# Kernel tuning notes

Hardware: AMD Instinct MI355X
Metric: run time of the kernel (lower is better)

Reference implementation:

```python
import jax
import jax.numpy as jnp
from jax import lax

D_MODEL = 1024
BATCH = 8
SEQ = 2048
DEPTH = 4
DEC_BATCH = 32
DEC_SEQ = 4
PAST_LEN = 16384
PAGE_SIZE = 128

N_A_LAYERS = DEPTH // 2
N_B_LAYERS = DEPTH - N_A_LAYERS
POOL_WINDOWS = (2, 4, 8, 16)
N_POOL_GROUPS = len(POOL_WINDOWS)
POOL_WIDTH = D_MODEL
POOL_GROUP = POOL_WIDTH // N_POOL_GROUPS
POOL_BUF = max(POOL_WINDOWS) - 1
MLA_HEADS = 8
QK_NOPE = 128
QK_ROPE = 64
V_HEAD = 128
KV_RANK = 256
Q_RANK = 384
MLA_WIDTH = MLA_HEADS * V_HEAD
MLA_SCALE = (QK_NOPE + QK_ROPE) ** -0.5
ROPE_THETA = 10000.0
Q_BLOCK = 128
MEM_TOKENS = 256
MEM_HEADS = 4
MEM_HEAD_DIM = 128
MEM_WIDTH = MEM_HEADS * MEM_HEAD_DIM
MEM_SCALE = MEM_HEAD_DIM ** -0.5
IN_A = 2 * POOL_WIDTH + 2 * MEM_WIDTH
IN_B = Q_RANK + MLA_WIDTH + 2 * MEM_WIDTH
OUT_W = POOL_WIDTH + MEM_WIDTH
EPS = 1e-6


def rmsnorm(x, g):
    xf = x.astype(jnp.float32)
    y = xf * lax.rsqrt(jnp.mean(xf * xf, axis=-1, keepdims=True) + EPS)
    return (y * g.astype(jnp.float32)).astype(x.dtype)


def rope(x, pos):
    half = x.shape[-1] // 2
    inv = ROPE_THETA ** (-jnp.arange(half, dtype=jnp.float32) / half)
    ang = pos.astype(jnp.float32)[:, None] * inv[None, :]
    cos = jnp.cos(ang)[None, :, None, :]
    sin = jnp.sin(ang)[None, :, None, :]
    xf = x.astype(jnp.float32)
    x1, x2 = xf[..., :half], xf[..., half:]
    return jnp.concatenate([x1 * cos - x2 * sin, x1 * sin + x2 * cos], axis=-1).astype(x.dtype)


def pool_mix(u_ext, pos, w_grp, scale):
    B = u_ext.shape[0]
    T = pos.shape[0]
    uf = u_ext.astype(jnp.float32)
    cs = jnp.concatenate([jnp.zeros((B, 1, POOL_WIDTH), jnp.float32), jnp.cumsum(uf, axis=1)], axis=1)
    end = cs[:, POOL_BUF + 1:]
    cur = uf[:, POOL_BUF:]
    groups = []
    for g, w in enumerate(POOL_WINDOWS):
        c0, c1 = g * POOL_GROUP, (g + 1) * POOL_GROUP
        start = cs[:, POOL_BUF + 1 - w: POOL_BUF + 1 - w + T, c0:c1]
        cnt = jnp.minimum(pos + 1, w).astype(jnp.float32)[None, :, None]
        groups.append((end[..., c0:c1] - start) / cnt - cur[..., c0:c1])
    pooled = jnp.stack(groups, axis=2)
    mixed = jnp.einsum('btgc,gcd->btgd', pooled, w_grp.astype(jnp.float32))
    return (mixed.reshape(B, T, POOL_WIDTH) * scale.astype(jnp.float32)).astype(u_ext.dtype)


def mem_project(mem, g, w):
    B, M, _ = mem.shape
    return (rmsnorm(mem, g) @ w).reshape(B, M, MEM_HEADS, MEM_HEAD_DIM)


def mem_attend(q, mk, mv):
    B, T = q.shape[0], q.shape[1]
    s = jnp.einsum('bthd,bmhd->bhtm', q, mk).astype(jnp.float32) * MEM_SCALE
    p = jax.nn.softmax(s, axis=-1).astype(mv.dtype)
    return jnp.einsum('bhtm,bmhd->bthd', p, mv).reshape(B, T, MEM_WIDTH)


def shared_latent_kv(x, pos, g_kv_in, w_kv_down, g_kv_latent):
    kv = rmsnorm(x, g_kv_in) @ w_kv_down
    ckv = rmsnorm(kv[..., :KV_RANK], g_kv_latent)
    krope = rope(kv[..., KV_RANK:][:, :, None, :], pos)[:, :, 0, :]
    return ckv, krope


def mla_attend(q_lat, q_rope, ckv, krope, qpos, kpos):
    s = (jnp.einsum('bthc,bsc->bhts', q_lat, ckv).astype(jnp.float32)
         + jnp.einsum('bthr,bsr->bhts', q_rope, krope).astype(jnp.float32)) * MLA_SCALE
    mask = kpos[None, :] <= qpos[:, None]
    s = jnp.where(mask[None, None], s, -1e30)
    p = jax.nn.softmax(s, axis=-1).astype(ckv.dtype)
    return jnp.einsum('bhts,bsc->bthc', p, ckv)


def mla_mix(c_q, pos, ckv, krope, g_q, w_q_up, w_k_up, w_v_up):
    B, T, _ = c_q.shape
    q = (rmsnorm(c_q, g_q) @ w_q_up).reshape(B, T, MLA_HEADS, QK_NOPE + QK_ROPE)
    q_rope = rope(q[..., QK_NOPE:], pos)
    q_lat = jnp.einsum('bthd,chd->bthc', q[..., :QK_NOPE], w_k_up)
    kpos = jnp.arange(ckv.shape[1], dtype=jnp.int32)
    if T >= Q_BLOCK and T % Q_BLOCK == 0:
        nb = T // Q_BLOCK
        ql = q_lat.reshape(B, nb, Q_BLOCK, MLA_HEADS, KV_RANK).swapaxes(0, 1)
        qr = q_rope.reshape(B, nb, Q_BLOCK, MLA_HEADS, QK_ROPE).swapaxes(0, 1)
        qp = pos.reshape(nb, Q_BLOCK)
        o = lax.map(lambda a: mla_attend(a[0], a[1], ckv, krope, a[2], kpos), (ql, qr, qp))
        o_lat = o.swapaxes(0, 1).reshape(B, T, MLA_HEADS, KV_RANK)
    else:
        o_lat = mla_attend(q_lat, q_rope, ckv, krope, pos, kpos)
    return jnp.einsum('bthc,chd->bthd', o_lat, w_v_up).reshape(B, T, MLA_WIDTH)


def trunk(x, pos, pool_prev, ckv_past, krope_past, mem_k, mem_v,
          g_norm, w_in_a, w_pool_grp, pool_scale, w_in_b, g_q_latent, w_q_up,
          g_kv_in, w_kv_down, g_kv_latent, w_k_up, w_v_up, w_out, g_final):
    B, T, _ = x.shape
    pool_new = []
    ckv_new = krope_new = ckv_all = krope_all = None
    for l in range(DEPTH):
        if l == N_A_LAYERS:
            ckv_new, krope_new = shared_latent_kv(x, pos, g_kv_in, w_kv_down, g_kv_latent)
            if ckv_past is None:
                ckv_all, krope_all = ckv_new, krope_new
            else:
                ckv_all = jnp.concatenate([ckv_past, ckv_new], axis=1)
                krope_all = jnp.concatenate([krope_past, krope_new], axis=1)
        h = rmsnorm(x, g_norm[l])
        if l < N_A_LAYERS:
            z = h @ w_in_a[l]
            u, gate_t, q_m, gate_m = jnp.split(z, [POOL_WIDTH, 2 * POOL_WIDTH, 2 * POOL_WIDTH + MEM_WIDTH], axis=-1)
            prev = jnp.zeros((B, POOL_BUF, POOL_WIDTH), u.dtype) if pool_prev is None else pool_prev[l]
            u_ext = jnp.concatenate([prev, u], axis=1)
            pool_new.append(u_ext[:, -POOL_BUF:])
            tok = pool_mix(u_ext, pos, w_pool_grp[l], pool_scale[l])
        else:
            j = l - N_A_LAYERS
            z = h @ w_in_b[j]
            c_q, gate_t, q_m, gate_m = jnp.split(z, [Q_RANK, Q_RANK + MLA_WIDTH, Q_RANK + MLA_WIDTH + MEM_WIDTH], axis=-1)
            tok = mla_mix(c_q, pos, ckv_all, krope_all, g_q_latent[j], w_q_up[j], w_k_up, w_v_up)
        mem_o = mem_attend(q_m.reshape(B, T, MEM_HEADS, MEM_HEAD_DIM), mem_k[l], mem_v[l])
        mixed = jnp.concatenate([tok * jax.nn.silu(gate_t), mem_o * jax.nn.silu(gate_m)], axis=-1)
        x = x + mixed @ w_out[l]
    return rmsnorm(x, g_final), jnp.stack(pool_new, axis=0), ckv_new, krope_new


def setup_inputs(seed: int = 0) -> dict:
    key = jax.random.key(seed)
    ks = jax.random.split(key, 32)
    f32 = jnp.float32

    def nrm(k, shape, scale=1.0):
        return jax.random.normal(k, shape, f32) * scale

    def gain(k, shape):
        return 1.0 + 0.02 * jax.random.normal(k, shape, f32)

    n_pages = PAST_LEN // PAGE_SIZE
    n_used = DEC_BATCH * n_pages
    n_pool = n_used + max(1, n_used // 4)
    page_table = jax.random.permutation(ks[7], n_pool)[:n_used].reshape(DEC_BATCH, n_pages).astype(jnp.int32)
    return {
        'x_prompt': nrm(ks[0], (BATCH, SEQ, D_MODEL)),
        'x_sample': nrm(ks[1], (DEC_BATCH, DEC_SEQ, D_MODEL)),
        'state_pool': nrm(ks[2], (N_A_LAYERS, DEC_BATCH, POOL_BUF, POOL_WIDTH)),
        'cache_ckv': nrm(ks[3], (n_pool, PAGE_SIZE, KV_RANK)),
        'cache_krope': nrm(ks[4], (n_pool, PAGE_SIZE, QK_ROPE)),
        'cache_mem_k': nrm(ks[5], (DEPTH, DEC_BATCH, MEM_TOKENS, MEM_HEADS, MEM_HEAD_DIM)),
        'cache_mem_v': nrm(ks[6], (DEPTH, DEC_BATCH, MEM_TOKENS, MEM_HEADS, MEM_HEAD_DIM)),
        'page_table': page_table,
        'mem_prompt': nrm(ks[8], (BATCH, MEM_TOKENS, D_MODEL)),
        'g_norm': gain(ks[9], (DEPTH, D_MODEL)),
        'w_in_a': nrm(ks[10], (N_A_LAYERS, D_MODEL, IN_A), D_MODEL ** -0.5),
        'w_pool_grp': nrm(ks[11], (N_A_LAYERS, N_POOL_GROUPS, POOL_GROUP, POOL_GROUP), POOL_GROUP ** -0.5),
        'pool_scale': gain(ks[12], (N_A_LAYERS, POOL_WIDTH)),
        'w_in_b': nrm(ks[13], (N_B_LAYERS, D_MODEL, IN_B), D_MODEL ** -0.5),
        'g_q_latent': gain(ks[14], (N_B_LAYERS, Q_RANK)),
        'w_q_up': nrm(ks[15], (N_B_LAYERS, Q_RANK, MLA_HEADS * (QK_NOPE + QK_ROPE)), Q_RANK ** -0.5),
        'g_kv_in': gain(ks[16], (D_MODEL,)),
        'w_kv_down': nrm(ks[17], (D_MODEL, KV_RANK + QK_ROPE), D_MODEL ** -0.5),
        'g_kv_latent': gain(ks[18], (KV_RANK,)),
        'w_k_up': nrm(ks[19], (KV_RANK, MLA_HEADS, QK_NOPE), KV_RANK ** -0.5),
        'w_v_up': nrm(ks[20], (KV_RANK, MLA_HEADS, V_HEAD), KV_RANK ** -0.5),
        'g_mem': gain(ks[21], (DEPTH, D_MODEL)),
        'w_mem_k': nrm(ks[22], (DEPTH, D_MODEL, MEM_WIDTH), D_MODEL ** -0.5),
        'w_mem_v': nrm(ks[23], (DEPTH, D_MODEL, MEM_WIDTH), D_MODEL ** -0.5),
        'w_out': nrm(ks[24], (DEPTH, OUT_W, D_MODEL), OUT_W ** -0.5),
        'g_final': gain(ks[25], (D_MODEL,)),
    }


def reference(x_prompt, x_sample, state_pool, cache_ckv, cache_krope, cache_mem_k, cache_mem_v,
              page_table, mem_prompt, g_norm, w_in_a, w_pool_grp, pool_scale, w_in_b, g_q_latent,
              w_q_up, g_kv_in, w_kv_down, g_kv_latent, w_k_up, w_v_up, g_mem, w_mem_k, w_mem_v,
              w_out, g_final):
    weights = (g_norm, w_in_a, w_pool_grp, pool_scale, w_in_b, g_q_latent, w_q_up,
               g_kv_in, w_kv_down, g_kv_latent, w_k_up, w_v_up, w_out, g_final)
    pos_p = jnp.arange(x_prompt.shape[1], dtype=jnp.int32)
    mem_k_p = jnp.stack([mem_project(mem_prompt, g_mem[l], w_mem_k[l]) for l in range(DEPTH)], axis=0)
    mem_v_p = jnp.stack([mem_project(mem_prompt, g_mem[l], w_mem_v[l]) for l in range(DEPTH)], axis=0)
    y_p, pool_p, ckv_p, krope_p = trunk(x_prompt, pos_p, None, None, None, mem_k_p, mem_v_p, *weights)
    db, n_pages = page_table.shape
    past = n_pages * cache_ckv.shape[1]
    ckv_past = cache_ckv[page_table].reshape(db, past, KV_RANK)
    krope_past = cache_krope[page_table].reshape(db, past, QK_ROPE)
    pos_s = past + jnp.arange(x_sample.shape[1], dtype=jnp.int32)
    y_s, pool_s, ckv_s, krope_s = trunk(x_sample, pos_s, state_pool, ckv_past, krope_past,
                                        cache_mem_k, cache_mem_v, *weights)
    return (y_p, y_s, pool_p, pool_s, ckv_p, krope_p, ckv_s, krope_s, mem_k_p, mem_v_p)
```

## Files before the change

kernel.hip:

```cpp
#include <hip/hip_runtime.h>
#include <cstdio>
#include <cstdint>

#define LAS __attribute__((address_space(3)))
typedef unsigned char uchar;
typedef unsigned short bf16_t;
typedef short bf16x8 __attribute__((ext_vector_type(8)));
typedef short s16x4 __attribute__((ext_vector_type(4)));
typedef float f32x2 __attribute__((ext_vector_type(2)));
typedef float f32x4 __attribute__((ext_vector_type(4)));
typedef float f32x16 __attribute__((ext_vector_type(16)));
typedef unsigned u32x2 __attribute__((ext_vector_type(2)));
typedef unsigned u32x4 __attribute__((ext_vector_type(4)));

constexpr int DM = 1024, PB = 8, PT = 2048, PM = PB * PT, SB = 32, ST = 4, SM = SB * ST, RP = 16640;
constexpr int KVR = 256, ROPE = 64, NOPE = 128, QRANK = 384, MLAH = 8, QHD = 192, QW = MLAH * QHD;
constexpr int MEMT = 256, MEMH = 4, MEMW = 512;
constexpr int INA = 3072, INB = 2432, OUTW = 1536, LDZ = 3072, NB2 = 2816, NB3 = 2560;
constexpr int NPAGES = 128, PAGE = 128, PAST = 16384, POOLBUF = 15;
constexpr float EPS = 1e-6f;
constexpr int ZA_U = 0, ZA_GT = 1024, ZA_QM = 2048, ZA_GM = 2560;
constexpr int ZB_CQ = 0, ZB_KR = 384, ZB_GT = 512, ZB_QM = 1536, ZB_GM = 2048, ZB_KV = 2560;

constexpr size_t O_YP = 0, O_YS = O_YP + (size_t)PM * DM, O_PSP = O_YS + (size_t)SM * DM, O_PSS = O_PSP + (size_t)2 * PB * 15 * DM, O_CKVP = O_PSS + (size_t)2 * SB * 15 * DM,
// ... 468 lines not shown
        for (int a = 0; a < 2; ++a) {
            const u32x4 w1 = *(const u32x4*)(Qw + 128 + 16 * a), w2 = *(const u32x4*)(Qw + 160 + 16 * a); float x1[8], x2[8], o1[8], o2[8]; unpack8(w1, x1); unpack8(w2, x2);
            const f32x2* tb = ropeq + (size_t)(wid * QBLK + r32) * 32 + 16 * a + 8 * hi;
#pragma unroll
            for (int j = 0; j < 8; ++j) { const f32x2 cs = tb[j]; o1[j] = x1[j] * cs.x - x2[j] * cs.y; o2[j] = x1[j] * cs.y + x2[j] * cs.x; }
            *(LAS u32x4*)(qrl + a * 1024) = pack8(o1); *(LAS u32x4*)(qrl + (2 + a) * 1024) = pack8(o2);
        }
    }
    const int sr = tid >> 4, sc = (tid & 15) * 8, vst0 = v_st(sr, sc), vst1 = v_st(32 + sr, sc);
    const int krow = tid >> 3, kcc = (tid & 7) * 8;
    const int vb0 = (int)(unsigned)(uintptr_t)V_lds + v_rd_base(lane);
    struct { bf16x8 vs0, vs1, ks0, ks1, kr; } sr_[SD];
#define SLOAD(i, k0) do { sr_[i].vs0 = *(const bf16x8*)(Vh + (size_t)((k0) + sr) * LDK + sc); sr_[i].vs1 = *(const bf16x8*)(Vh + (size_t)((k0) + 32 + sr) * LDK + sc); \
    sr_[i].ks0 = *(const bf16x8*)(Kh + (size_t)((k0) + sr) * LDK + sc); sr_[i].ks1 = *(const bf16x8*)(Kh + (size_t)((k0) + 32 + sr) * LDK + sc); \
    if constexpr (DQK == 192) sr_[i].kr = *(const bf16x8*)(Krp + (size_t)((k0) + krow) * 64 + kcc); } while (0)
#define SWRITE(b, i) do { *(LAS bf16x8*)(V_lds + (b) * SHM_V + vst0) = sr_[i].vs0; *(LAS bf16x8*)(V_lds + (b) * SHM_V + vst1) = sr_[i].vs1; const int kc = sc * 2; \
    *(LAS bf16x8*)(K_lds + (b) * SHM_K + KSWZ(sr, kc)) = sr_[i].ks0; *(LAS bf16x8*)(K_lds + (b) * SHM_K + KSWZ(32 + sr, kc)) = sr_[i].ks1; \
    if constexpr (DQK == 192) *(LAS bf16x8*)(Kr_lds + (b) * SHM_KR + KRSWZ(krow, kcc * 2)) = sr_[i].kr; } while (0)
#define SWAIT() do { if constexpr (SD == 2) { if constexpr (DQK == 192) asm volatile("s_waitcnt vmcnt(5)" ::: "memory"); else asm volatile("s_waitcnt vmcnt(4)" ::: "memory"); } \
    else asm volatile("s_waitcnt vmcnt(0)" ::: "memory"); } while (0)
#define RESC(a) do { if (__any((a) < 1.f)) { if (hi == 0) al_l[r32] = (a); asm volatile("s_waitcnt lgkmcnt(0)" ::: "memory"); \
    _Pragma("unroll") for (int d = 0; d < 4; ++d) _Pragma("unroll") for (int r = 0; r < 16; ++r) o[d][r] *= al_l[crow(r, hi)]; } } while (0)
#define MASK(P0, P1, tile) do { if constexpr (CAUSAL) { if ((tile) >= diag0) causal_mask(P0, P1, (tile) - diag0, wid * QBLK + r32, hi); } } while (0)
    f32x16 pA0, pA1, pB0, pB1; float mnA, mnB, alA, alB; bf16x8 pa0, pa1, pa2, pa3;
    constexpr int SE = 0, SO = SD - 1;
    SLOAD(SE, 0); asm volatile("s_waitcnt vmcnt(0)" ::: "memory"); SWRITE(0, SE); __syncthreads();
    qkt<DQK>(pA0, pA1, K_lds, Kr_lds, qr, qrl, r32, hi); MASK(pA0, pA1, 0); partialSM<DQK>(pA0, pA1, m_reg, mnA, alA);
    SLOAD(SO, KVBLK); if constexpr (SD == 2) { if (2 < NT) SLOAD(SE, 2 * KVBLK); }
    SWAIT(); SWRITE(1, SO); __syncthreads();
    for (int j = 1; j + 1 < NT; j += 2) {
        SBAR(); qkt<DQK>(pB0, pB1, K_lds + SHM_K, Kr_lds + SHM_KR, qr, qrl, r32, hi); MASK(pB0, pB1, j);
        finishSM(pA0, pA1, alA, l_reg, pa0, pa1, pa2, pa3); SBAR();
        SLOAD(SO, (j + SD) * KVBLK); SBAR();
        pv_d0(o, vb0, pa0, pa1, pa2, pa3); partialSM<DQK>(pB0, pB1, m_reg, mnB, alB);
        __syncthreads(); SWAIT(); SWRITE(0, SE);
        RESC(alB); __syncthreads();
        SBAR(); qkt<DQK>(pA0, pA1, K_lds, Kr_lds, qr, qrl, r32, hi); MASK(pA0, pA1, j + 1);
        finishSM(pB0, pB1, alB, l_reg, pa0, pa1, pa2, pa3); SBAR();
        if (SD == 1 || j + 3 < NT) SLOAD(SE, (j + 1 + SD) * KVBLK); SBAR();
        pv_d0(o, vb0 + SHM_V, pa0, pa1, pa2, pa3); partialSM<DQK>(pA0, pA1, m_reg, mnA, alA);
        __syncthreads(); SWAIT(); SWRITE(1, SO);
        RESC(alA); __syncthreads();
    }
    SBAR(); qkt<DQK>(pB0, pB1, K_lds + SHM_K, Kr_lds + SHM_KR, qr, qrl, r32, hi); MASK(pB0, pB1, NT - 1);
    finishSM(pA0, pA1, alA, l_reg, pa0, pa1, pa2, pa3); SBAR();
    pv_d0(o, vb0, pa0, pa1, pa2, pa3); partialSM<DQK>(pB0, pB1, m_reg, mnB, alB);
    __syncthreads(); RESC(alB);
    finishSM(pB0, pB1, alB, l_reg, pa0, pa1, pa2, pa3); SBAR();
    pv_d0(o, vb0 + SHM_V, pa0, pa1, pa2, pa3);
    if (hi == 0) li_l[r32] = l_reg; asm volatile("s_waitcnt lgkmcnt(0)" ::: "memory");
    float rli[16];
#pragma unroll
    for (int r = 0; r < 16; ++r) rli[r] = __builtin_amdgcn_rcpf(li_l[crow(r, hi)]);
#pragma unroll
    for (int r = 0; r < 16; ++r) { const size_t orow = (size_t)(wid * QBLK + crow(r, hi));
#pragma unroll
        for (int d0 = 0; d0 < 4; ++d0) { const int col = d0 * 32 + r32; const float g = bf2f(gate[orow * LDZ + col]);
            outp[orow * OUTW + col] = (bf16_t)(cvt_pk_bf16(o[d0][r] * rli[r] * silu(g), 0.f) & 0xffffu); } }
#undef SLOAD
#undef SWRITE
#undef SWAIT
#undef RESC
#undef MASK
}
}
namespace dec {
constexpr int BUFB = 40960, OFF_KR = 32768, OFF_WS = 2 * BUFB, LDS_BYTES = OFF_WS + 8 * 64 * 4;
__device__ __forceinline__ unsigned off_b(unsigned row, unsigned ch) { return 256u * row + 16u * (ch ^ (((row & 3) << 2) | ((row >> 2) & 3))); }
__device__ __forceinline__ unsigned row_read_addr(unsigned lane, unsigned s) { return off_b(lane & 31, 2 * s + (lane >> 5)); }
__device__ __forceinline__ unsigned tr_read_addr(unsigned lane, unsigned c, unsigned ks, unsigned t) {
    const unsigned h = lane >> 5, blk = (lane >> 4) & 1, q = (lane & 15) >> 2, p = lane & 3;
    return off_b(16 * ks + 8 * h + 4 * t + q, 4 * c + 2 * blk + (p >> 1)) + 8 * (p & 1);
}
__device__ __forceinline__ s16x4 tr_rd(unsigned addr) { s16x4 r; asm volatile("ds_read_b64_tr_b16 %0, %1" : "=&v"(r) : "v"(addr) : "memory"); return r; }

__device__ __forceinline__ void decode_unit(const bf16_t* __restrict__ Qd, const float* __restrict__ cckv, const float* __restrict__ ckr, const int* __restrict__ pt,
                                            float* __restrict__ Opart, float* __restrict__ ML, LAS uchar* lds) {
    int tid_ = threadIdx.x; asm volatile("" : "+v"(tid_));
    const int tid = tid_, wid = tid >> 6, lane = tid & 63, r32 = lane & 31, hi = lane >> 5;
    LAS float* al_l = (LAS float*)(lds + OFF_WS) + wid * 64;
    bf16x8 qr[20];
#pragma unroll
    for (int s = 0; s < 20; ++s) qr[s] = *(const bf16x8*)(Qd + (size_t)r32 * 320 + s * 16 + hi * 8);
    float m_reg = -1e30f, l_reg = 0.f; f32x16 o = {};
    f32x4 sv[10];
    const int kc = lane & 15, kq = lane >> 4;
    const unsigned wck = (unsigned)((lane >> 5) * 2 * 8192) + ((lane & 1) << 3);
    const unsigned ldsb = (unsigned)(uintptr_t)lds;
    const int pw = wid >> 2, cw = wid & 3;
#define DLOAD(j) do { const int page = pt[(j) >> 1]; const size_t krow = (size_t)page * 128 + ((j) & 1) * 64 + wid * 8; \
    const float* s0 = cckv + krow * 256 + 4 * lane; const float* s1 = ckr + (krow + kq) * 64 + 4 * kc; \
    _Pragma("unroll") for (int i = 0; i < 8; ++i) sv[i] = __builtin_nontemporal_load((const f32x4*)(s0 + i * 256)); \
    sv[8] = __builtin_nontemporal_load((const f32x4*)s1); sv[9] = __builtin_nontemporal_load((const f32x4*)(s1 + 4 * 64)); } while (0)
#define DWRITE(b) do { _Pragma("unroll") for (int i = 0; i < 8; ++i) { const int key = wid * 8 + i; u32x2 w; w.x = cvt_pk_bf16(sv[i][0], sv[i][1]); w.y = cvt_pk_bf16(sv[i][2], sv[i][3]); \
        *(LAS u32x2*)(lds + (b) * BUFB + wck + (key >> 5) * 8192 + off_b(key & 31, (lane & 31) >> 1)) = w; } \
    _Pragma("unroll") for (int i = 0; i < 2; ++i) { const int key = wid * 8 + kq + 4 * i; u32x2 w; w.x = cvt_pk_bf16(sv[8 + i][0], sv[8 + i][1]); w.y = cvt_pk_bf16(sv[8 + i][2], sv[8 + i][3]); \
        *(LAS u32x2*)(lds + (b) * BUFB + OFF_KR + key * 128 + (((kc >> 1) ^ (key & 7)) << 4) + ((kc & 1) << 3)) = w; } } while (0)
    constexpr int NT = 32;
    DLOAD(0); DWRITE(0); __syncthreads();
    for (int j = 0; j < NT; ++j) {
        const int b = j & 1;
        if (j + 1 < NT) DLOAD(j + 1);
        const LAS uchar* B = lds + b * BUFB;
        f32x16 p0 = {}, p1 = {};
#pragma unroll
        for (int s = 0; s < 16; ++s) { const unsigned ra = row_read_addr(lane, s & 7);
            const bf16x8 k0 = *(const LAS bf16x8*)(B + ((s >> 3) * 2 + 0) * 8192 + ra), k1 = *(const LAS bf16x8*)(B + ((s >> 3) * 2 + 1) * 8192 + ra);
            p0 = __builtin_amdgcn_mfma_f32_32x32x16_bf16(k0, qr[s], p0, 0, 0, 0); p1 = __builtin_amdgcn_mfma_f32_32x32x16_bf16(k1, qr[s], p1, 0, 0, 0); }
#pragma unroll
        for (int s = 0; s < 4; ++s) { const int chk = 2 * s + hi;
            const bf16x8 k0 = *(const LAS bf16x8*)(B + OFF_KR + r32 * 128 + ((chk ^ (r32 & 7)) << 4)), k1 = *(const LAS bf16x8*)(B + OFF_KR + (32 + r32) * 128 + ((chk ^ (r32 & 7)) << 4));
// ... 126 lines not shown
#pragma unroll
      for (int j = 0; j < 4; ++j) { tl[k * 65 + n8 + j] = a[j]; tl[k * 65 + n8 + 4 + j] = b[j]; } }
    __syncthreads();
    { const int n = tid >> 3, k8 = (tid & 7) * 8; const float cs = t.cscale ? t.cscale[n0 + n] : 1.0f; float v[8];
#pragma unroll
      for (int j = 0; j < 8; ++j) v[j] = tl[(k8 + j) * 65 + n] * cs;
      *(u32x4*)(t.dst + (size_t)(n0 + n) * t.dld + k0 + k8) = pack8(v); }
    __syncthreads();
}
__device__ __forceinline__ void sincos_d(float angf, float& c, float& s) {
    const double x = (double)angf; const double kd = rint(x * 0.63661977236758134308); const int q = (int)((long long)kd & 3);
    double r = fma(-kd, 1.57079632679489655800e+00, x); r = fma(-kd, 6.12323399573676603587e-17, r);
    const double r2 = r * r;
    double sp = -7.6471637318198164759e-13; sp = fma(sp, r2, 1.6059043836821614599e-10); sp = fma(sp, r2, -2.5052108385441718775e-08); sp = fma(sp, r2, 2.7557319223985890653e-06);
    sp = fma(sp, r2, -1.9841269841269841270e-04); sp = fma(sp, r2, 8.3333333333333333333e-03); sp = fma(sp, r2, -1.6666666666666666667e-01); const double sn = fma(sp * r2, r, r);
    double cp = 4.7794773323873852974e-14; cp = fma(cp, r2, -1.1470745597729724714e-11); cp = fma(cp, r2, 2.0876756987868098979e-09); cp = fma(cp, r2, -2.7557319223985890653e-07);
    cp = fma(cp, r2, 2.4801587301587301587e-05); cp = fma(cp, r2, -1.3888888888888888889e-03); cp = fma(cp, r2, 4.1666666666666666667e-02); cp = fma(cp, r2, -0.5); const double cn = fma(cp, r2, 1.0);
    const double ss = (q == 0) ? sn : (q == 1) ? cn : (q == 2) ? -sn : -cn, cc = (q == 0) ? cn : (q == 1) ? -sn : (q == 2) ? -cn : sn;
    c = (float)cc; s = (float)ss;
}

__device__ __forceinline__ void prologue(const float* const* in, float* out, uchar* ws, LAS uchar* lds, int G, int bid) {
    const int tid = otid(), lane = tid & 63, wid = tid >> 6;
    for (int gt = bid; gt < TJ_TOTAL; gt += G) { int j = 0, r = gt; for (; j < NTJ; ++j) { const int n = tj_tiles(j); if (r < n) break; r -= n; }
        const TJ t = get_tj(j, in, ws); transpose_tile(t, r, (LAS float*)lds, tid); }
    const size_t gtid = (size_t)bid * 512 + tid, gstride = (size_t)G * 512;
    { bf16_t* WINB = (bf16_t*)(ws + WS_WINB);
      for (size_t i = gtid; i < (size_t)(64 + 128) * DM / 8; i += gstride) { const size_t e = i * 8; bf16_t* p = (e < (size_t)64 * DM) ? WINB + (size_t)448 * DM + e : WINB + ((size_t)NB2 + 384) * DM + (e - (size_t)64 * DM);
          *(u32x4*)p = (u32x4){0u, 0u, 0u, 0u}; }
      bf16_t* WKUPN = (bf16_t*)(ws + WS_WKUPN);
      for (size_t i = gtid; i < (size_t)256 * 1024 / 8; i += gstride) { const float* s = in[19] + i * 8; const f32x4 a = *(const f32x4*)s, b = *(const f32x4*)(s + 4);
          const float v[8] = {a[0], a[1], a[2], a[3], b[0], b[1], b[2], b[3]}; *(u32x4*)(WKUPN + i * 8) = pack8(v); } }
    { bf16_t* XB = (bf16_t*)(ws + WS_XB); bf16_t* MH = (bf16_t*)(ws + WS_MHAT); float* ssp = (float*)(ws + WS_SSP); float* ssps = (float*)(ws + WS_SSPS);
      const int nrows = PM + SM + 2048;
      for (int row = bid * 8 + wid; row < nrows; row += G * 8) {
          const float* src = row < PM ? in[0] + (size_t)row * DM : row < PM + SM ? in[1] + (size_t)(row - PM) * DM : in[8] + (size_t)(row - PM - SM) * DM;
          f32x4 v[4]; float s = 0.f;
#pragma unroll
          for (int i = 0; i < 4; ++i) { v[i] = *(const f32x4*)(src + 256 * i + 4 * lane); s += sum4(v[i] * v[i]); }
#pragma unroll
          for (int o = 32; o >= 1; o >>= 1) s += __shfl_xor(s, o);
          float sc = 1.0f; bf16_t* dst;
          if (row < PM + SM) { dst = XB + (size_t)row * DM; if (row < PM) { if (lane < 16) ssp[(size_t)row * 16 + lane] = lane == 0 ? s : 0.f; } else { if (lane < 32) ssps[(row - PM) * 32 + lane] = lane == 0 ? s : 0.f; } }
          else { dst = MH + (size_t)(row - PM - SM) * DM; sc = rsqrtf(s * (1.0f / 1024.0f) + EPS); }
#pragma unroll
          for (int i = 0; i < 4; ++i) { u32x2 w; w.x = cvt_pk_bf16(v[i][0] * sc, v[i][1] * sc); w.y = cvt_pk_bf16(v[i][2] * sc, v[i][3] * sc); *(u32x2*)(dst + 256 * i + 4 * lane) = w; } } }
    { f32x2* tab = (f32x2*)(ws + WS_ROPE);
      for (size_t e = gtid; e < (size_t)2052 * 32; e += gstride) { const int p = (int)(e >> 5), i = (int)(e & 31); const int pos = p < 2048 ? p : PAST + (p - 2048);
          const float inv = (float)exp2(-(double)i * (13.287712379549449 / 32.0)); const float ang = (float)pos * inv; float c, s; sincos_d(ang, c, s); tab[e] = (f32x2){c, s}; } }
    { for (size_t e = gtid; e < (size_t)2 * SB * 11 * DM / 4; e += gstride) { const size_t f = e * 4; const int c = (int)(f % DM); const size_t rr = f / DM; const int i = (int)(rr % 11); const size_t lb = rr / 11;
          *(f32x4*)(out + O_PSS + (lb * 15 + i) * DM + c) = *(const f32x4*)(in[2] + (lb * 15 + 4 + i) * DM + c); } }
}

__device__ __forceinline__ void pooling(int l, const float* const* in, float* out, uchar* ws, int G, int bid) {
    const bf16_t* Z = (const bf16_t*)(ws + WS_Z); bf16_t* PO = (bf16_t*)(ws + WS_POOLED);
    const size_t gtid = (size_t)bid * 512 + otid(), gstride = (size_t)G * 512;
    for (size_t idx = gtid; idx < (size_t)PM * 128; idx += gstride) { const int row = (int)(idx >> 7), cv = (int)(idx & 127), g = cv >> 5, w = 2 << g, t = row & (PT - 1), n = (t + 1 < w) ? t + 1 : w;
        const bf16_t* p = Z + (size_t)row * LDZ + cv * 8; float ut[8], s[8]; unpack8(*(const u32x4*)p, ut);
#pragma unroll
        for (int j = 0; j < 8; ++j) s[j] = ut[j];
        for (int i = 1; i < n; ++i) { float x[8]; unpack8(*(const u32x4*)(p - (size_t)i * LDZ), x);
#pragma unroll
            for (int j = 0; j < 8; ++j) s[j] += x[j]; }
        const float rn = 1.0f / (float)n; float o[8];
#pragma unroll
        for (int j = 0; j < 8; ++j) o[j] = s[j] * rn - ut[j];
        *(u32x4*)(PO + (size_t)row * DM + cv * 8) = pack8(o);
        if (t >= PT - POOLBUF) { float* q = out + O_PSP + (((size_t)l * PB + (row >> 11)) * 15 + (t - (PT - POOLBUF))) * DM + cv * 8; *(f32x4*)q = (f32x4){ut[0], ut[1], ut[2], ut[3]}; *(f32x4*)(q + 4) = (f32x4){ut[4], ut[5], ut[6], ut[7]}; } }
    for (size_t idx = gtid; idx < (size_t)SM * 128; idx += gstride) { const int r = (int)(idx >> 7), cv = (int)(idx & 127), g = cv >> 5, w = 2 << g, b = r >> 2, t = r & 3;
        const float* prev = in[2] + ((size_t)l * SB + b) * 15 * DM + cv * 8; const bf16_t* us = Z + ((size_t)PM + b * 4) * LDZ + cv * 8; float ut[8], s[8];
        unpack8(*(const u32x4*)(us + (size_t)t * LDZ), ut);
#pragma unroll
        for (int j = 0; j < 8; ++j) s[j] = ut[j];
        for (int i = 1; i < w; ++i) { const int e = 15 + t - i; float x[8];
            if (e >= 15) unpack8(*(const u32x4*)(us + (size_t)(e - 15) * LDZ), x);
            else { const f32x4 a = *(const f32x4*)(prev + (size_t)e * DM), bb = *(const f32x4*)(prev + (size_t)e * DM + 4); x[0] = a[0]; x[1] = a[1]; x[2] = a[2]; x[3] = a[3]; x[4] = bb[0]; x[5] = bb[1]; x[6] = bb[2]; x[7] = bb[3]; }
#pragma unroll
            for (int j = 0; j < 8; ++j) s[j] += x[j]; }
        const float rn = 1.0f / (float)w; float o[8];
#pragma unroll
        for (int j = 0; j < 8; ++j) o[j] = s[j] * rn - ut[j];
        *(u32x4*)(PO + ((size_t)PM + r) * DM + cv * 8) = pack8(o);
        float* q = out + O_PSS + (((size_t)l * SB + b) * 15 + 11 + t) * DM + cv * 8; *(f32x4*)q = (f32x4){ut[0], ut[1], ut[2], ut[3]}; *(f32x4*)(q + 4) = (f32x4){ut[4], ut[5], ut[6], ut[7]}; }
}

__device__ __forceinline__ void kvpost(const float* const* in, float* out, uchar* ws, int G, int bid) {
    const float* KV = (const float*)(ws + WS_KVRAW); bf16_t* CB = (bf16_t*)(ws + WS_CKVB); bf16_t* KB = (bf16_t*)(ws + WS_KROPEB); const f32x2* tab = (const f32x2*)(ws + WS_ROPE);
    const int tid = otid(), lane = tid & 63, wid = tid >> 6; const f32x4 gl = *(const f32x4*)(in[18] + 4 * lane);
    for (int row = bid * 8 + wid; row < PM + SM; row += G * 8) { const float* p = KV + (size_t)row * 320; const f32x4 v = *(const f32x4*)(p + 4 * lane); float s = sum4(v * v);
#pragma unroll
        for (int o = 32; o >= 1; o >>= 1) s += __shfl_xor(s, o);
        const float rs = rsqrtf(s * (1.0f / 256.0f) + EPS); const f32x4 c = v * rs * gl;
        float* oc = row < PM ? out + O_CKVP + (size_t)row * KVR : out + O_CKVS + (size_t)(row - PM) * KVR; float* ok = row < PM ? out + O_KRP + (size_t)row * ROPE : out + O_KRS + (size_t)(row - PM) * ROPE;
        *(f32x4*)(oc + 4 * lane) = c; u32x2 w; w.x = cvt_pk_bf16(c[0], c[1]); w.y = cvt_pk_bf16(c[2], c[3]); *(u32x2*)(CB + (size_t)row * KVR + 4 * lane) = w;
        if (lane < 32) { const int ti = row < PM ? (row & (PT - 1)) : 2048 + ((row - PM) & 3); const f32x2 cs = tab[(size_t)ti * 32 + lane]; const float x1 = p[256 + lane], x2 = p[288 + lane];
            const float o1 = x1 * cs.x - x2 * cs.y, o2 = x1 * cs.y + x2 * cs.x; ok[lane] = o1; ok[32 + lane] = o2;
            KB[(size_t)row * ROPE + lane] = (bf16_t)(cvt_pk_bf16(o1, 0.f) & 0xffffu); KB[(size_t)row * ROPE + 32 + lane] = (bf16_t)(cvt_pk_bf16(o2, 0.f) & 0xffffu); } }
}
__device__ __forceinline__ void sq_rope(uchar* ws, int G, int bid) {
    const bf16_t* Q = (const bf16_t*)(ws + WS_Q); bf16_t* QD = (bf16_t*)(ws + WS_QDEC); const f32x2* tab = (const f32x2*)(ws + WS_ROPE);
    for (size_t e = (size_t)bid * 512 + otid(); e < (size_t)SM * MLAH * 32; e += (size_t)G * 512) { const int i = (int)(e & 31), h = (int)((e >> 5) & 7), r = (int)(e >> 8), b = r >> 2, t = r & 3;
        const bf16_t* q = Q + ((size_t)PM + r) * QW + h * QHD + NOPE; const float x1 = bf2f(q[i]), x2 = bf2f(q[32 + i]); const f32x2 cs = tab[(size_t)(2048 + t) * 32 + i];
        bf16_t* o = QD + ((size_t)b * 32 + t * 8 + h) * 320 + 256; o[i] = (bf16_t)(cvt_pk_bf16(x1 * cs.x - x2 * cs.y, 0.f) & 0xffffu); o[32 + i] = (bf16_t)(cvt_pk_bf16(x1 * cs.y + x2 * cs.x, 0.f) & 0xffffu); }
}
__device__ __forceinline__ void final_norm(const float* const* in, float* out, uchar* ws, int G, int bid) {
    const float* XR = (const float*)(ws + WS_XRES); const float* ssp = (const float*)(ws + WS_SSP); const float* ssps = (const float*)(ws + WS_SSPS);
    const int tid = otid(), lane = tid & 63, wid = tid >> 6;
    for (int row = bid * 8 + wid; row < PM + SM; row += G * 8) { const float rs = row < PM ? rs_from16(ssp + (size_t)row * 16) : rs_from32(ssps + (row - PM) * 32);
        float* o = row < PM ? out + O_YP + (size_t)row * DM : out + O_YS + (size_t)(row - PM) * DM; const float* x = XR + (size_t)row * DM;
#pragma unroll
        for (int i = 0; i < 4; ++i) { const int c = 256 * i + 4 * lane; *(f32x4*)(o + c) = *(const f32x4*)(x + c) * rs * *(const f32x4*)(in[25] + c); } }
}
}
#define XB_TMO      128
#define XB_XCNT(j)  (256  + 64 * (j))
#define XB_XSUB(j)  (1280 + 64 * (j))
#define XB_XGEN(j)  (2304 + 64 * (j))
#define XB_TOP      3328
#define XB_TOPGEN   3392
#define XCD_BAR_WORDS 3456
#define XB_SPIN_CAP (1u << 22)
// ... 52 lines not shown

constexpr int LDS_BYTES = 144 * 1024, MISC_OFF = 136 * 1024;
static_assert(pg8::STAGE_BYTES <= MISC_OFF && att::LDS_BYTES <= MISC_OFF && dec::LDS_BYTES <= MISC_OFF && sg::LDS_BYTES <= MISC_OFF && dec::SMEM_LDS <= MISC_OFF, "LDS budget");
constexpr int NPHASE = 24;
struct Params { const float* in[26]; float* out; uchar* ws; int ph_lo, ph_hi; };

template <class T> __device__ __forceinline__ T* launder(T* p) { asm volatile("" : "+s"(p)); return p; }
#define PHASE_PTRS \
    uchar* const ws = launder(P.ws); float* const out = launder(P.out); const float* const* in = P.in; (void)in; (void)out; \
    bf16_t* const XB = (bf16_t*)(ws + WS_XB); float* const XR = (float*)(ws + WS_XRES); bf16_t* const Z = (bf16_t*)(ws + WS_Z); bf16_t* const MX = (bf16_t*)(ws + WS_MIXED); \
    bf16_t* const PO = (bf16_t*)(ws + WS_POOLED); bf16_t* const QB = (bf16_t*)(ws + WS_Q); float* const ssp = (float*)(ws + WS_SSP); float* const ssps = (float*)(ws + WS_SSPS); \
    float* const ssq = (float*)(ws + WS_SSQ); float* const KVRAW = (float*)(ws + WS_KVRAW); bf16_t* const MEMB = (bf16_t*)(ws + WS_MEMB); \
    (void)XB; (void)XR; (void)Z; (void)MX; (void)PO; (void)QB; (void)ssp; (void)ssps; (void)ssq; (void)KVRAW; (void)MEMB;

__global__ void __launch_bounds__(512, 2) yoco_fwd(Params P) {
    extern __shared__ __attribute__((aligned(16))) uchar lds_raw[];
    LAS uchar* lds = (LAS uchar*)lds_raw;
    const int tid = threadIdx.x, G = gridDim.x, bid = blockIdx.x;
    volatile LAS unsigned* misc = (volatile LAS unsigned*)(lds + MISC_OFF);
    if (tid < 4) misc[tid] = 0u;
    __syncthreads();
    const int lo = P.ph_lo, hi = P.ph_hi; const bool multi = (hi - lo) > 1;
    XcdBarrier bar; bar.bar = (unsigned*)(P.ws + WS_CTL); bar.x = 0; bar.st = misc;
    if (multi) bar = xcd_barrier_post((unsigned*)(P.ws + WS_CTL), misc);
#ifndef EN_MASK
#define EN_MASK 0xffff
#endif
#define EN(t) ((EN_MASK >> (t)) & 1)
#ifndef REP_MASK
#define REP_MASK 0
#endif
#define NREP(t, first) ((((REP_MASK >> (t)) & 1) && (first)) ? 2 : 1)
#define IN(k) (lo <= (k) && (k) < hi)
#define SEAM(k) do { if (IN(k) && IN((k) + 1)) xcd_barrier(bar); } while (0)
#define SUNITS(u, n) for (int u = G - 1 - bid; u < (n); u += G)

    if (EN(0) && IN(0)) for (int rep = 0; rep < NREP(0, true); ++rep) { if (rep) xcd_barrier(bar); PHASE_PTRS ew::prologue(in, out, ws, lds, G, bid); }
    SEAM(0);

#pragma unroll 1
    for (int l = 0; l < 2; ++l) {
        const int pb = 1 + 4 * l;
        if (EN(1) && IN(pb)) for (int rep = 0; rep < NREP(1, l == 0); ++rep) { if (rep) xcd_barrier(bar);
            PHASE_PTRS
            { pg8::Gemm g{XB, (const bf16_t*)(ws + WS_WINA) + (size_t)l * INA * DM, DM, DM, DM, 0}; pg8::StaticOrder S; S.init(PM / 256, INA / 256, G, bid);
              pg8::EpiZ E{Z, ssp, nullptr, nullptr}; pg8::gemm_phase(lds, g, S, E); }
            if (l == 0) { pg8::Gemm g{(const bf16_t*)(ws + WS_MHAT), (const bf16_t*)(ws + WS_WMEM), DM, DM, DM, 0}; pg8::StaticOrder S; S.init(2048 / 256, 4096 / 256, G, bid);
              pg8::EpiMem E{out + O_MEMK, MEMB}; pg8::gemm_phase(lds, g, S, E); }
            SUNITS(u, INA / 64) { sg::EpiZ E{Z, ssps, nullptr, nullptr}; sg::sgemm_unit(lds, XB + (size_t)PM * DM, DM, (const bf16_t*)(ws + WS_WINA) + (size_t)l * INA * DM, DM, DM, u * 64, E); }
        }
        SEAM(pb);
        if (EN(2) && IN(pb + 1)) for (int rep = 0; rep < NREP(2, l == 0); ++rep) { if (rep) xcd_barrier(bar);
            PHASE_PTRS
            ew::pooling(l, in, out, ws, G, bid);
            for (int u = bid; u < PB * MEMH * 8; u += G) { const int b = u >> 5, h = (u >> 3) & 3, x = u & 7; const size_t r0 = (size_t)b * PT + 256 * x;
                const bf16_t* Kh = MEMB + (size_t)b * 256 * 4096 + l * 1024 + h * 128;
                att::attn_body<128, false, 1, LDZ, 4096>(Z + r0 * LDZ + ZA_QM + h * 128, Kh, Kh + 512, nullptr, nullptr, Z + r0 * LDZ + ZA_GM + h * 128, MX + r0 * OUTW + 1024 + h * 128, 4, 0, lds);
                __syncthreads(); }
            SUNITS(u, SB * MEMH) { const int b = u >> 2, h = u & 3; const size_t r0 = (size_t)PM + b * 4; const size_t ko = (((size_t)l * SB + b) * MEMT * MEMH + h) * 128;
                dec::smem_unit(Z + r0 * LDZ + ZA_QM + h * 128, Z + r0 * LDZ + ZA_GM + h * 128, in[5] + ko, in[6] + ko, MX + r0 * OUTW + 1024 + h * 128, lds); }
        }
        SEAM(pb + 1);
        if (EN(3) && IN(pb + 2)) for (int rep = 0; rep < NREP(3, l == 0); ++rep) { if (rep) xcd_barrier(bar);
            PHASE_PTRS
            { pg8::Gemm g{PO, (const bf16_t*)(ws + WS_WGRP) + (size_t)l * 4 * 65536, DM, 256, 256, 256}; pg8::StaticOrder S; S.init(PM / 256, 4, G, bid);
              pg8::EpiGrp E{Z, MX}; pg8::gemm_phase(lds, g, S, E); }
            SUNITS(u, 16) { const int g = u >> 2; sg::EpiGrp E{Z, MX, g * 256};
                sg::sgemm_unit(lds, PO + (size_t)PM * DM + g * 256, DM, (const bf16_t*)(ws + WS_WGRP) + ((size_t)l * 4 + g) * 65536, 256, 256, (u & 3) * 64, E); }
        }
        SEAM(pb + 2);
        if (EN(4) && IN(pb + 3)) for (int rep = 0; rep < NREP(4, l == 0); ++rep) { if (rep) xcd_barrier(bar);
            PHASE_PTRS
            const float* baseP = l == 0 ? in[0] : XR; const float* baseS = l == 0 ? in[1] : XR + (size_t)PM * DM;
            { pg8::Gemm g{MX, (const bf16_t*)(ws + WS_WOUT) + (size_t)l * DM * OUTW, OUTW, OUTW, OUTW, 0}; pg8::StaticOrder S; S.init(PM / 256, DM / 256, G, bid);
              pg8::EpiOut E{baseP, XR, XB, ssp}; pg8::gemm_phase(lds, g, S, E); }
            SUNITS(u, DM / 64) { sg::EpiOut E{baseS, XR, XB, ssps};
                sg::sgemm_unit(lds, MX + (size_t)PM * OUTW, OUTW, (const bf16_t*)(ws + WS_WOUT) + (size_t)l * DM * OUTW, OUTW, OUTW, u * 64, E); }
        }
        SEAM(pb + 3);
    }

#pragma unroll 1
    for (int j = 0; j < 2; ++j) {
        const int l = 2 + j, pb = 9 + 7 * j; const int NB = j == 0 ? NB2 : NB3;
        if (EN(5) && IN(pb)) for (int rep = 0; rep < NREP(5, j == 0); ++rep) { if (rep) xcd_barrier(bar);
            PHASE_PTRS
            const bf16_t* WB = (const bf16_t*)(ws + WS_WINB) + (size_t)j * NB2 * DM; float* kvr = j == 0 ? KVRAW : nullptr;
            { pg8::Gemm g{XB, WB, DM, DM, DM, 0}; pg8::StaticOrder S; S.init(PM / 256, NB / 256, G, bid);
              pg8::EpiZ E{Z, ssp, ssq, kvr}; pg8::gemm_phase(lds, g, S, E); }
            SUNITS(u, NB / 64) { sg::EpiZ E{Z, ssps, ssq, kvr}; sg::sgemm_unit(lds, XB + (size_t)PM * DM, DM, WB, DM, DM, u * 64, E); }
        }
        SEAM(pb);
        if (EN(6) && IN(pb + 1)) for (int rep = 0; rep < NREP(6, j == 0); ++rep) { if (rep) xcd_barrier(bar);
            PHASE_PTRS
            if (j == 0) ew::kvpost(in, out, ws, G, bid);
            { pg8::Gemm g{Z + ZB_CQ, (const bf16_t*)(ws + WS_WQUP) + (size_t)j * QW * QRANK, LDZ, QRANK, QRANK, 0}; pg8::StaticOrder S; S.init(PM / 256, QW / 256, G, bid);
              pg8::EpiQ E{QB, ssq}; pg8::gemm_phase(lds, g, S, E); }
            for (int u = bid; u < PB * MEMH * 8; u += G) { const int b = u >> 5, h = (u >> 3) & 3, x = u & 7; const size_t r0 = (size_t)b * PT + 256 * x;
                const bf16_t* Kh = MEMB + (size_t)b * 256 * 4096 + l * 1024 + h * 128;
                att::attn_body<128, false, 1, LDZ, 4096>(Z + r0 * LDZ + ZB_QM + h * 128, Kh, Kh + 512, nullptr, nullptr, Z + r0 * LDZ + ZB_GM + h * 128, MX + r0 * OUTW + 1024 + h * 128, 4, 0, lds);
                __syncthreads(); }
            SUNITS(u, QW / 64) { sg::EpiQ E{QB, ssq}; sg::sgemm_unit(lds, Z + (size_t)PM * LDZ + ZB_CQ, LDZ, (const bf16_t*)(ws + WS_WQUP) + (size_t)j * QW * QRANK, QRANK, QRANK, u * 64, E); }
            SUNITS(u, SB * MEMH) { const int b = u >> 2, h = u & 3; const size_t r0 = (size_t)PM + b * 4; const size_t ko = (((size_t)l * SB + b) * MEMT * MEMH + h) * 128;
                dec::smem_unit(Z + r0 * LDZ + ZB_QM + h * 128, Z + r0 * LDZ + ZB_GM + h * 128, in[5] + ko, in[6] + ko, MX + r0 * OUTW + 1024 + h * 128, lds); }
        }
        SEAM(pb + 1);
        if (EN(7) && IN(pb + 2)) for (int rep = 0; rep < NREP(7, j == 0); ++rep) { if (rep) xcd_barrier(bar);
// ... 76 lines not shown
```

Baseline: 2.215 ms.

## Use sliding-window pooling over 16-row blocks and stage attention output through LDS

The prompt pooling branch now gives each wave a 16-row block of one channel group and keeps a running window sum in registers. Each input row is loaded once per block rather than up to 16 times per output row. The cross-attention epilogue writes its normalized output tile to LDS and reads it back row-contiguous, so the gate loads and output stores become 16-byte vectors instead of scattered 2-byte accesses. Repetition counters (NREP 15/16) are wrapped around the pooling and attention loops for per-section timing experiments; at their default of one repeat they add no work.

```diff
diff --git a/kernel.hip b/kernel.hip
--- a/kernel.hip
+++ b/kernel.hip
@@ -544,11 +544,21 @@
     float rli[16];
 #pragma unroll
     for (int r = 0; r < 16; ++r) rli[r] = __builtin_amdgcn_rcpf(li_l[crow(r, hi)]);
-#pragma unroll
-    for (int r = 0; r < 16; ++r) { const size_t orow = (size_t)(wid * QBLK + crow(r, hi));
-#pragma unroll
-        for (int d0 = 0; d0 < 4; ++d0) { const int col = d0 * 32 + r32; const float g = bf2f(gate[orow * LDZ + col]);
-            outp[orow * OUTW + col] = (bf16_t)(cvt_pk_bf16(o[d0][r] * rli[r] * silu(g), 0.f) & 0xffffu); } }
+    { LAS uchar* ot = lds + OFF_QR + wid * 4096; const int orow = lane >> 1, ocb = (lane & 1) * 32; const size_t grow = (size_t)(wid * QBLK + orow);
+#pragma unroll
+      for (int hf = 0; hf < 2; ++hf) {
+#pragma unroll
+          for (int r = 0; r < 16; ++r)
+#pragma unroll
+              for (int dd = 0; dd < 2; ++dd) *(LAS bf16_t*)(ot + crow(r, hi) * 128 + (dd * 32 + r32) * 2) = (bf16_t)(cvt_pk_bf16(o[2 * hf + dd][r] * rli[r], 0.f) & 0xffffu);
+          asm volatile("s_waitcnt lgkmcnt(0)" ::: "memory");
+#pragma unroll
+          for (int c = 0; c < 4; ++c) { const u32x4 ov = *(const LAS u32x4*)(ot + orow * 128 + ocb * 2 + c * 16); const u32x4 gv = *(const u32x4*)(gate + grow * LDZ + hf * 64 + ocb + c * 8);
+              float of[8], gf[8]; unpack8(ov, of); unpack8(gv, gf);
+#pragma unroll
+              for (int q = 0; q < 8; ++q) of[q] *= silu(gf[q]);
+              *(u32x4*)(outp + grow * OUTW + hf * 64 + ocb + c * 8) = pack8(of); }
+          asm volatile("s_waitcnt lgkmcnt(0)" ::: "memory"); } }
 #undef SLOAD
 #undef SWRITE
 #undef SWAIT
@@ -781,21 +791,31 @@
           *(f32x4*)(out + O_PSS + (lb * 15 + i) * DM + c) = *(const f32x4*)(in[2] + (lb * 15 + 4 + i) * DM + c); } }
 }
 
+template <int W> __device__ __forceinline__ void pool16(const bf16_t* __restrict__ zc, bf16_t* __restrict__ po, float* __restrict__ ps, bool bstart) {
+    u32x2 uu[15 + W];
+#pragma unroll
+    for (int i = 0; i < W - 1; ++i) uu[i] = bstart ? (u32x2){0u, 0u} : *(const u32x2*)(zc - (ptrdiff_t)(W - 1 - i) * LDZ);
+#pragma unroll
+    for (int k = 0; k < 16; ++k) uu[W - 1 + k] = *(const u32x2*)(zc + (size_t)k * LDZ);
+    float s0 = 0.f, s1 = 0.f, s2 = 0.f, s3 = 0.f;
+#pragma unroll
+    for (int i = 0; i < W - 1; ++i) { s0 += bf_lo(uu[i].x); s1 += bf_hi(uu[i].x); s2 += bf_lo(uu[i].y); s3 += bf_hi(uu[i].y); }
+#pragma unroll
+    for (int k = 0; k < 16; ++k) { const u32x2 c = uu[W - 1 + k]; const float c0 = bf_lo(c.x), c1 = bf_hi(c.x), c2 = bf_lo(c.y), c3 = bf_hi(c.y);
+        s0 += c0; s1 += c1; s2 += c2; s3 += c3;
+        const float rn = (bstart && k < W - 1) ? 1.0f / (float)(k + 1) : 1.0f / (float)W;
+        u32x2 o; o.x = cvt_pk_bf16(s0 * rn - c0, s1 * rn - c1); o.y = cvt_pk_bf16(s2 * rn - c2, s3 * rn - c3); *(u32x2*)(po + (size_t)k * DM) = o;
+        if (ps != nullptr && k >= 1) *(f32x4*)(ps + (size_t)(k - 1) * DM) = (f32x4){c0, c1, c2, c3};
+        const u32x2 d = uu[k]; s0 -= bf_lo(d.x); s1 -= bf_hi(d.x); s2 -= bf_lo(d.y); s3 -= bf_hi(d.y); }
+}
 __device__ __forceinline__ void pooling(int l, const float* const* in, float* out, uchar* ws, int G, int bid) {
     const bf16_t* Z = (const bf16_t*)(ws + WS_Z); bf16_t* PO = (bf16_t*)(ws + WS_POOLED);
-    const size_t gtid = (size_t)bid * 512 + otid(), gstride = (size_t)G * 512;
-    for (size_t idx = gtid; idx < (size_t)PM * 128; idx += gstride) { const int row = (int)(idx >> 7), cv = (int)(idx & 127), g = cv >> 5, w = 2 << g, t = row & (PT - 1), n = (t + 1 < w) ? t + 1 : w;
-        const bf16_t* p = Z + (size_t)row * LDZ + cv * 8; float ut[8], s[8]; unpack8(*(const u32x4*)p, ut);
-#pragma unroll
-        for (int j = 0; j < 8; ++j) s[j] = ut[j];
-        for (int i = 1; i < n; ++i) { float x[8]; unpack8(*(const u32x4*)(p - (size_t)i * LDZ), x);
-#pragma unroll
-            for (int j = 0; j < 8; ++j) s[j] += x[j]; }
-        const float rn = 1.0f / (float)n; float o[8];
-#pragma unroll
-        for (int j = 0; j < 8; ++j) o[j] = s[j] * rn - ut[j];
-        *(u32x4*)(PO + (size_t)row * DM + cv * 8) = pack8(o);
-        if (t >= PT - POOLBUF) { float* q = out + O_PSP + (((size_t)l * PB + (row >> 11)) * 15 + (t - (PT - POOLBUF))) * DM + cv * 8; *(f32x4*)q = (f32x4){ut[0], ut[1], ut[2], ut[3]}; *(f32x4*)(q + 4) = (f32x4){ut[4], ut[5], ut[6], ut[7]}; } }
+    const int tid = otid(), lane = tid & 63, wid = tid >> 6;
+    for (int pr = bid * 8 + wid; pr < (PM / 16) * 4; pr += G * 8) { const int g = pr & 3, blk = pr >> 2, r0 = blk * 16, t0 = r0 & (PT - 1), c4 = g * 256 + lane * 4;
+        const bf16_t* zc = Z + (size_t)r0 * LDZ + c4; bf16_t* po = PO + (size_t)r0 * DM + c4; const bool bstart = (t0 == 0);
+        float* ps = (t0 == PT - 16) ? out + O_PSP + (((size_t)l * PB + (r0 >> 11)) * 15) * DM + c4 : nullptr;
+        if (g == 0) pool16<2>(zc, po, ps, bstart); else if (g == 1) pool16<4>(zc, po, ps, bstart); else if (g == 2) pool16<8>(zc, po, ps, bstart); else pool16<16>(zc, po, ps, bstart); }
+    const size_t gtid = (size_t)bid * 512 + tid, gstride = (size_t)G * 512;
     for (size_t idx = gtid; idx < (size_t)SM * 128; idx += gstride) { const int r = (int)(idx >> 7), cv = (int)(idx & 127), g = cv >> 5, w = 2 << g, b = r >> 2, t = r & 3;
         const float* prev = in[2] + ((size_t)l * SB + b) * 15 * DM + cv * 8; const bf16_t* us = Z + ((size_t)PM + b * 4) * LDZ + cv * 8; float ut[8], s[8];
         unpack8(*(const u32x4*)(us + (size_t)t * LDZ), ut);
@@ -954,7 +974,8 @@
         SEAM(pb);
         if (EN(2) && IN(pb + 1)) for (int rep = 0; rep < NREP(2, l == 0); ++rep) { if (rep) xcd_barrier(bar);
             PHASE_PTRS
-            ew::pooling(l, in, out, ws, G, bid);
+            for (int rep2 = 0; rep2 < NREP(15, l == 0); ++rep2) ew::pooling(l, in, out, ws, G, bid);
+            for (int rep3 = 0; rep3 < NREP(16, l == 0); ++rep3)
             for (int u = bid; u < PB * MEMH * 8; u += G) { const int b = u >> 5, h = (u >> 3) & 3, x = u & 7; const size_t r0 = (size_t)b * PT + 256 * x;
                 const bf16_t* Kh = MEMB + (size_t)b * 256 * 4096 + l * 1024 + h * 128;
                 att::attn_body<128, false, 1, LDZ, 4096>(Z + r0 * LDZ + ZA_QM + h * 128, Kh, Kh + 512, nullptr, nullptr, Z + r0 * LDZ + ZA_GM + h * 128, MX + r0 * OUTW + 1024 + h * 128, 4, 0, lds);
```

Measured after the change: 1.982 ms. 1.12x faster.
